# Optimization experiments

Hardware: AMD Instinct MI355X
Metric: run time of the kernel (lower is better)

Reference implementation:

```python
import math, functools
import jax, jax.numpy as jnp
from jax import lax
import numpy as np

D_MODEL = 1024
BATCH = 8
SEQ = 8192
DEPTH = 1
DEC_BATCH = 32
DEC_SEQ = 16
PAST_LEN = 4096

CHUNK = 64
EPS = 1e-6
SSD_HEADS = 16
SSD_HEAD_DIM = 64
D_SSM = SSD_HEADS * SSD_HEAD_DIM
SSD_GROUPS = 2
D_STATE = 128
CONV_W = 4
D_CONV = D_SSM + 2 * SSD_GROUPS * D_STATE
FOX_HEADS = 8
FOX_HEAD_DIM = 64
D_FOX = FOX_HEADS * FOX_HEAD_DIM
Q_BLOCK = 128
D_MIX = D_SSM + D_FOX
SPLIT_SIZES = (D_SSM, D_CONV, SSD_HEADS, D_FOX, D_FOX, D_FOX, FOX_HEADS)
D_IN_PROJ = sum(SPLIT_SIZES)
D_FF = 4 * D_MODEL


def rms_norm(x, g):
    xf = x.astype(jnp.float32)
    y = xf * lax.rsqrt(jnp.mean(xf * xf, axis=-1, keepdims=True) + EPS)
    return (y * g.astype(jnp.float32)).astype(x.dtype)


def split_proj(u):
    idx = [int(i) for i in np.cumsum(SPLIT_SIZES)[:-1]]
    return jnp.split(u, idx, axis=-1)


def causal_conv(xbc, conv_prev, conv_w, conv_b):
    L = xbc.shape[1]
    xp = jnp.concatenate([conv_prev.astype(xbc.dtype), xbc], axis=1)
    out = conv_b + sum(xp[:, k:k + L] * conv_w[k] for k in range(CONV_W))
    return jax.nn.silu(out), xp[:, -(CONV_W - 1):]


def ssd_scan(x, dt, A, Bm, Cm, state0):
    b, L, H, P = x.shape
    cl = min(CHUNK, L)
    nc = L // cl
    R = H // SSD_GROUPS

    def chunks(t):
        return jnp.moveaxis(t.reshape((b, nc, cl) + t.shape[2:]), 1, 0)

    xs = chunks(x.reshape(b, L, SSD_GROUPS, R, P) * dt.reshape(b, L, SSD_GROUPS, R)[..., None])
    dA = chunks((dt * A).reshape(b, L, SSD_GROUPS, R))
    Bs, Cs = chunks(Bm), chunks(Cm)
    mask = jnp.tril(jnp.ones((cl, cl), dtype=bool))[None, :, :, None, None]

    def step(state, inp):
        xc, dAc, Bc, Cc = inp
        acs = jnp.cumsum(dAc, axis=1)
        seg = acs[:, :, None] - acs[:, None, :]
        decay = jnp.exp(jnp.where(mask, seg, -jnp.inf))
        cb = jnp.einsum("blgn,bsgn->blsg", Cc, Bc)
        y_diag = jnp.einsum("blsg,blsgr,bsgrp->blgrp", cb, decay, xc)
        y_off = jnp.einsum("blgn,bgrpn,blgr->blgrp", Cc, state, jnp.exp(acs))
        tail = jnp.exp(acs[:, -1:] - acs)
        new_state = state * jnp.exp(acs[:, -1])[..., None, None] + jnp.einsum(
            "bsgn,bsgr,bsgrp->bgrpn", Bc, tail, xc)
        return new_state, y_diag + y_off

    final, ys = lax.scan(step, state0.reshape(b, SSD_GROUPS, R, P, D_STATE), (xs, dA, Bs, Cs))
    y = jnp.moveaxis(ys, 0, 1).reshape(b, L, H, P)
    return y, final.reshape(b, H, P, D_STATE)


def ssd_mixer(z, xbc, dt_raw, conv_prev, ssm_prev, conv_w, conv_b, dt_bias, A_log, D_skip, ssd_norm_w):
    b, L, _ = z.shape
    f32 = jnp.float32
    xbc_c, conv_state = causal_conv(xbc, conv_prev, conv_w, conv_b)
    xs, Bm, Cm = jnp.split(xbc_c.astype(f32), [D_SSM, D_SSM + SSD_GROUPS * D_STATE], axis=-1)
    dt = jax.nn.softplus(dt_raw.astype(f32) + dt_bias.astype(f32))
    A = -jnp.exp(A_log.astype(f32))
    x_h = xs.reshape(b, L, SSD_HEADS, SSD_HEAD_DIM)
    y, ssm_state = ssd_scan(x_h, dt, A,
                            Bm.reshape(b, L, SSD_GROUPS, D_STATE),
                            Cm.reshape(b, L, SSD_GROUPS, D_STATE),
                            ssm_prev.astype(f32))
    y = y + x_h * D_skip.astype(f32)[:, None]
    y = y.reshape(b, L, D_SSM) * jax.nn.silu(z.astype(f32))
    yg = y.reshape(b, L, SSD_GROUPS, D_SSM // SSD_GROUPS)
    yg = yg * lax.rsqrt(jnp.mean(yg * yg, axis=-1, keepdims=True) + EPS)
    y = yg.reshape(b, L, D_SSM) * ssd_norm_w.astype(f32)
    return y.astype(z.dtype), ssm_state, conv_state


def fox_project(q, k, v, f_raw, f_bias, q_norm_w, k_norm_w):
    b, L, _ = q.shape
    shp = (b, L, FOX_HEADS, FOX_HEAD_DIM)
    q = rms_norm(q.reshape(shp), q_norm_w)
    k = rms_norm(k.reshape(shp), k_norm_w)
    v = v.reshape(shp)
    logf = jax.nn.log_sigmoid(f_raw.astype(jnp.float32) + f_bias.astype(jnp.float32))
    return q, k, v, logf


def fox_attend(q, k, v, cq, ck, q_pos, k_pos):
    f32 = jnp.float32
    s = jnp.einsum("bthd,bshd->bhts", q.astype(f32), k.astype(f32)) * (FOX_HEAD_DIM ** -0.5)
    bias = jnp.transpose(cq, (0, 2, 1))[..., :, None] - jnp.transpose(ck, (0, 2, 1))[..., None, :]
    allowed = k_pos[None, :] <= q_pos[:, None]
    s = jnp.where(allowed, s + bias, -jnp.inf)
    p = jax.nn.softmax(s, axis=-1)
    return jnp.einsum("bhts,bshd->bthd", p, v.astype(f32))


def fox_prompt(q, k, v, logf):
    b, L, H, d = q.shape
    c = jnp.cumsum(logf, axis=1)
    nb = L // Q_BLOCK
    qb = jnp.moveaxis(q.reshape(b, nb, Q_BLOCK, H, d), 1, 0)
    cb = jnp.moveaxis(c.reshape(b, nb, Q_BLOCK, H), 1, 0)
    pos = jnp.arange(L)
    pb = pos.reshape(nb, Q_BLOCK)
    out = lax.map(lambda a: fox_attend(a[0], k, v, a[1], c, a[2], pos), (qb, cb, pb))
    return jnp.moveaxis(out, 0, 1).reshape(b, L, H * d)


def fox_sample(q, k, v, logf, cache_k, cache_v, cache_logf):
    b, T, H, d = q.shape
    past = cache_k.shape[1]
    k_all = jnp.concatenate([cache_k.astype(jnp.float32), k.astype(jnp.float32)], axis=1)
    v_all = jnp.concatenate([cache_v.astype(jnp.float32), v.astype(jnp.float32)], axis=1)
    c_all = jnp.cumsum(jnp.concatenate([cache_logf.astype(jnp.float32), logf], axis=1), axis=1)
    q_pos = past + jnp.arange(T)
    k_pos = jnp.arange(past + T)
    out = fox_attend(q, k_all, v_all, c_all[:, past:], c_all, q_pos, k_pos)
    return out.reshape(b, T, H * d)


def trunk_layer(x, conv_prev, ssm_prev, fox_fn, norm1_w, w_in, conv_w, conv_b, dt_bias, A_log,
                D_skip, ssd_norm_w, f_bias, q_norm_w, k_norm_w, w_out, norm2_w, w_up, w_down):
    h = rms_norm(x, norm1_w)
    u = jnp.einsum("bld,de->ble", h, w_in)
    z, xbc, dt_raw, q, k, v, f_raw = split_proj(u)
    y_ssd, ssm_state, conv_state = ssd_mixer(z, xbc, dt_raw, conv_prev, ssm_prev, conv_w, conv_b,
                                             dt_bias, A_log, D_skip, ssd_norm_w)
    q, k, v, logf = fox_project(q, k, v, f_raw, f_bias, q_norm_w, k_norm_w)
    y_fox = fox_fn(q, k, v, logf).astype(x.dtype)
    mix = jnp.concatenate([y_ssd, y_fox], axis=-1)
    x = x + jnp.einsum("ble,ed->bld", mix, w_out)
    h = rms_norm(x, norm2_w)
    x = x + jnp.einsum("blf,fd->bld", jnp.square(jax.nn.relu(jnp.einsum("bld,df->blf", h, w_up))), w_down)
    return x, (k, v, logf, ssm_state, conv_state)


def setup_inputs(seed: int = 0) -> dict:
    key = jax.random.key(seed)
    ks = jax.random.split(key, 24)
    f32 = jnp.float32

    def nrm(k, shape, scale=1.0):
        return scale * jax.random.normal(k, shape, f32)

    x_prompt = nrm(ks[0], (BATCH, SEQ, D_MODEL))
    x_sample = nrm(ks[1], (DEC_BATCH, DEC_SEQ, D_MODEL))
    cache_k = nrm(ks[2], (DEPTH, DEC_BATCH, PAST_LEN, FOX_HEADS, FOX_HEAD_DIM))
    cache_v = nrm(ks[3], (DEPTH, DEC_BATCH, PAST_LEN, FOX_HEADS, FOX_HEAD_DIM))
    cache_logf = jax.nn.log_sigmoid(2.5 + nrm(ks[4], (DEPTH, DEC_BATCH, PAST_LEN, FOX_HEADS)))
    state_ssm = nrm(ks[5], (DEPTH, DEC_BATCH, SSD_HEADS, SSD_HEAD_DIM, D_STATE), 0.1)
    state_conv = nrm(ks[6], (DEPTH, DEC_BATCH, CONV_W - 1, D_CONV))
    norm1_w = 1.0 + nrm(ks[7], (DEPTH, D_MODEL), 0.01)
    w_in = nrm(ks[8], (DEPTH, D_MODEL, D_IN_PROJ), D_MODEL ** -0.5)
    conv_w = nrm(ks[9], (DEPTH, CONV_W, D_CONV), CONV_W ** -0.5)
    conv_b = nrm(ks[10], (DEPTH, D_CONV), 0.01)
    dt_init = jnp.exp(jax.random.uniform(ks[11], (DEPTH, SSD_HEADS), f32, math.log(1e-3), math.log(1e-1)))
    dt_bias = dt_init + jnp.log(-jnp.expm1(-dt_init))
    A_log = jnp.log(jax.random.uniform(ks[12], (DEPTH, SSD_HEADS), f32, 1.0, 16.0))
    D_skip = 1.0 + nrm(ks[13], (DEPTH, SSD_HEADS), 0.01)
    ssd_norm_w = 1.0 + nrm(ks[14], (DEPTH, D_SSM), 0.01)
    f_bias = jax.random.uniform(ks[15], (DEPTH, FOX_HEADS), f32, 1.0, 4.0)
    q_norm_w = 1.0 + nrm(ks[16], (DEPTH, FOX_HEAD_DIM), 0.01)
    k_norm_w = 1.0 + nrm(ks[17], (DEPTH, FOX_HEAD_DIM), 0.01)
    w_out = nrm(ks[18], (DEPTH, D_MIX, D_MODEL), D_MIX ** -0.5)
    norm2_w = 1.0 + nrm(ks[19], (DEPTH, D_MODEL), 0.01)
    w_up = nrm(ks[20], (DEPTH, D_MODEL, D_FF), D_MODEL ** -0.5)
    w_down = nrm(ks[21], (DEPTH, D_FF, D_MODEL), D_FF ** -0.5)
    return {"x_prompt": x_prompt, "x_sample": x_sample, "cache_k": cache_k, "cache_v": cache_v,
            "cache_logf": cache_logf, "state_ssm": state_ssm, "state_conv": state_conv,
            "norm1_w": norm1_w, "w_in": w_in, "conv_w": conv_w, "conv_b": conv_b, "dt_bias": dt_bias,
            "A_log": A_log, "D_skip": D_skip, "ssd_norm_w": ssd_norm_w, "f_bias": f_bias,
            "q_norm_w": q_norm_w, "k_norm_w": k_norm_w, "w_out": w_out, "norm2_w": norm2_w,
            "w_up": w_up, "w_down": w_down}


def reference(x_prompt, x_sample, cache_k, cache_v, cache_logf, state_ssm, state_conv,
              norm1_w, w_in, conv_w, conv_b, dt_bias, A_log, D_skip, ssd_norm_w, f_bias,
              q_norm_w, k_norm_w, w_out, norm2_w, w_up, w_down):
    b_p = x_prompt.shape[0]
    y_prompt, y_sample = x_prompt, x_sample
    p_states, s_states = [], []
    for l in range(DEPTH):
        wl = (norm1_w[l], w_in[l], conv_w[l], conv_b[l], dt_bias[l], A_log[l], D_skip[l],
              ssd_norm_w[l], f_bias[l], q_norm_w[l], k_norm_w[l], w_out[l], norm2_w[l], w_up[l], w_down[l])
        conv0 = jnp.zeros((b_p, CONV_W - 1, D_CONV), x_prompt.dtype)
        ssm0 = jnp.zeros((b_p, SSD_HEADS, SSD_HEAD_DIM, D_STATE), jnp.float32)
        y_prompt, st_p = trunk_layer(y_prompt, conv0, ssm0, fox_prompt, *wl)
        p_states.append(st_p)
        fox_fn = functools.partial(fox_sample, cache_k=cache_k[l], cache_v=cache_v[l], cache_logf=cache_logf[l])
        y_sample, st_s = trunk_layer(y_sample, state_conv[l], state_ssm[l], fox_fn, *wl)
        s_states.append(st_s)
    p_k = jnp.stack([s[0] for s in p_states])
    p_v = jnp.stack([s[1] for s in p_states])
    p_logf = jnp.stack([s[2] for s in p_states])
    p_ssm = jnp.stack([s[3] for s in p_states])
    p_conv = jnp.stack([s[4] for s in p_states])
    s_k = jnp.stack([s[0] for s in s_states])
    s_v = jnp.stack([s[1] for s in s_states])
    s_logf = jnp.stack([s[2] for s in s_states])
    s_ssm = jnp.stack([s[3] for s in s_states])
    s_conv = jnp.stack([s[4] for s in s_states])
    return (y_prompt, y_sample, p_k, p_v, p_logf, p_ssm, p_conv, s_k, s_v, s_logf, s_ssm, s_conv)
```

## Files before the change

kernel.hip:

```cpp
#include <hip/hip_runtime.h>
#include <hip/hip_cooperative_groups.h>
#include <hip/hip_bf16.h>
#include <cstdio>
#include <cstdint>
#include <cmath>
namespace cg = cooperative_groups;

constexpr int DMODEL = 1024, PSEQ = 8192, PB = 8, MP = PB * PSEQ  , SBATCH = 32, SSEQ = 16, MS = SBATCH * SSEQ  , MT = MP + MS  ;
constexpr int PAST = 4096, NIN = 4352  , DFF = 4096, DMIX = 1536, DCONV = 1536;
constexpr float EPSN = 1e-6f, L2E = 1.4426950408889634f;
constexpr size_t O_Y = 0, O_PK = 67633152, O_PV = 101187584, O_PLF = 134742016, O_PSSM = 135266304, O_PCONV = 136314880, O_SK = 136351744, O_SV = 136613888,
                 O_SLF = 136876032, O_SSSM = 136880128, O_SCONV = 141074432, O_END = 141221888;
constexpr size_t MiB = 1u << 20;
constexpr size_t WS_CTR = 1120 * 1024, WS_SS1 = 0, WS_GSS = 512 * 1024, WS_DAT = 1088 * 1024, WS_CP = 2 * MiB, WS_WIN = 4 * MiB, WS_WOUT = WS_WIN + 8704 * 1024, WS_WUP = WS_WOUT + 3 * MiB, WS_WDN = WS_WUP + 8 * MiB;
constexpr size_t WS_XN = 32 * MiB, WS_DT = 161 * MiB, WS_SL = 166 * MiB, WS_ZS = 294 * MiB, WS_XBC = 423 * MiB, WS_QB = 617 * MiB, WS_KB = 682 * MiB, WS_VB = 747 * MiB, WS_MIX = 812 * MiB,
                 WS_H = 294 * MiB, WS_HIST = 1006 * MiB, WS_GSSP = 1012 * MiB, WS_SS1P = 1014 * MiB, WS_END = 1019 * MiB;
static_assert(WS_WDN + 8 * MiB <= WS_XN && WS_XN + (size_t)MT * 1024 * 2 <= WS_DT && WS_DT + (size_t)MT * 64 <= WS_SL && WS_SL + 128 * MiB <= WS_ZS, "ws map 1");
static_assert(WS_ZS + (size_t)MT * 2048 <= WS_XBC && WS_XBC + (size_t)(MT + 64) * 3072 <= WS_QB && WS_QB + (size_t)MT * 1024 <= WS_KB && WS_KB + (size_t)MT * 1024 <= WS_VB && WS_VB + (size_t)MT * 1024 <= WS_MIX, "ws map 2");
static_assert(WS_MIX + (size_t)MT * 3072 <= WS_END && WS_H + (size_t)MT * 8192 <= WS_MIX, "ws map 3");

typedef unsigned short bf16_t;
typedef short bf16x8 __attribute__((ext_vector_type(8)));
typedef float f32x4 __attribute__((ext_vector_type(4)));
typedef float f32x16 __attribute__((ext_vector_type(16)));
typedef unsigned u32x4 __attribute__((ext_vector_type(4)));
typedef unsigned u32x2 __attribute__((ext_vector_type(2)));
typedef float f32x2_t_ __attribute__((ext_vector_type(2)));
typedef __bf16 bf16x2_t_ __attribute__((ext_vector_type(2)));
__device__ __forceinline__ unsigned cvtpk(float lo, float hi) { f32x2_t_ v = {lo, hi}; bf16x2_t_ b = __builtin_convertvector(v, bf16x2_t_); return __builtin_bit_cast(unsigned, b); }
__device__ __forceinline__ float bf2f(unsigned u16) { return __uint_as_float(u16 << 16); }
__device__ __forceinline__ float silu_f(float v) { return v * __builtin_amdgcn_rcpf(1.0f + __expf(-v)); }
__device__ __forceinline__ float softplus_f(float v) { return v > 20.f ? v : log1pf(__expf(v)); }
__device__ __forceinline__ float logsigmoid_f(float v) { return fminf(v, 0.f) - log1pf(__expf(-fabsf(v))); }
__device__ __forceinline__ int crow_(int r, int hi) { return (r & 3) + 8 * (r >> 2) + 4 * hi; }
__device__ __forceinline__ void gatomic_add(float* p, float v) { (void)__builtin_amdgcn_global_atomic_fadd_f32((__attribute__((address_space(1))) float*)p, v); }
namespace pg8 {
#define PG8_LAS __attribute__((address_space(3)))
typedef unsigned short bf16_t;
typedef short bf16x8 __attribute__((ext_vector_type(8)));
typedef float f32x4 __attribute__((ext_vector_type(4)));
typedef unsigned u32x4 __attribute__((ext_vector_type(4)));
constexpr int BM = 256, BK = 64, HALF = 128, HTB = HALF * BK * 2  , STAGE_BYTES = 8 * HTB, NXCD = 8, WGM = 8;

__host__ __device__ __forceinline__ int lds_byte(int r, int c) { const int st = (r >> 4) * 2 + (c >> 5), rr = r & 15, cc = c & 31, ob = rr * 64 + cc * 2; return st * 1024 + (ob ^ (((ob >> 9) & 1) << 5)); }
__host__ __device__ __forceinline__ void stage_rc(int b, int& R, int& C) { const int st = b / 1024, sb = b % 1024, swz = sb ^ (((sb >> 9) & 1) << 5); R = (st >> 1) * 16 + swz / 64; C = (st & 1) * 32 + (swz % 64) / 2; }
__host__ __device__ __forceinline__ int perm32(int rho) { const int n = rho >> 4, i = rho & 15; return 8 * (i >> 2) + 4 * n + (i & 3); }

struct Unit { int pm, pn, k0; };
struct Gemm { const bf16_t* A; const bf16_t* Bt; int M, N, K, nt; };

struct StaticOrder {
    int nM, nN, nwg, G, c;
    __host__ __device__ void init(int M, int N, int G_, int c_) { nM = M / BM; nN = N / BM; nwg = nM * nN; G = G_; c = c_; }
    __host__ __device__ bool next(int i, Unit& u) const {
        const long L = (long)i * G + c; if (L >= nwg) return false;
        int wgid = (int)L; { const int q = nwg / NXCD, r = nwg % NXCD, xcd = wgid % NXCD, off = wgid / NXCD; wgid = (xcd < r ? xcd * (q + 1) : r * (q + 1) + (xcd - r) * q) + off; }
        const int nig = WGM * nN, gid = wgid / nig, fm = gid * WGM, gsz = (nM - fm) < WGM ? (nM - fm) : WGM;
        u.pm = fm + ((wgid % nig) % gsz); u.pn = (wgid % nig) / gsz; u.k0 = 0; return true;
    }
    __device__ __forceinline__ void a_ready(const Unit&) const {}
    __device__ __forceinline__ void done(const Unit&) const {}
};

struct ListOrder {
    int G, c, count, ntiles, pm0, npn, ksplit;
    __device__ __forceinline__ bool next(int i, Unit& u) const { const int L = i * G + c; if (L >= count) return false; const int tile = L % ntiles, ks = L / ntiles; u.pm = pm0 + tile / npn; u.pn = tile % npn; u.k0 = ks * ksplit; return true; }
    __device__ __forceinline__ void a_ready(const Unit&) const {}
    __device__ __forceinline__ void done(const Unit&) const {}
};

__device__ __forceinline__ void st_bf16x8(bf16_t* p, f32x4 a, f32x4 b) { u32x4 w; w.x = cvtpk(a[0], a[1]); w.y = cvtpk(a[2], a[3]); w.z = cvtpk(b[0], b[1]); w.w = cvtpk(b[2], b[3]); *(u32x4*)p = w; }
struct EpiIn {
    static constexpr bool PERM = true, AFTER_DRAIN = false, KHOOK = false;
    bf16_t *Zs, *XBC, *Qb, *Kb, *Vb; float* DT; float* out; const float *dt_bias, *f_bias, *qw, *kw; bf16_t* HIST;
    __device__ __forceinline__ void operator()(const f32x4 (&acc)[2][2][4][2], const Unit& u, int wr, int wc, int fr, int fq) const {
        const int pn = u.pn; const int lc = pn * 256 + wc * 64 + fq * 8;
        if (pn < 10) {
#pragma unroll
            for (int ai = 0; ai < 2; ++ai)
#pragma unroll
                for (int m = 0; m < 4; ++m) { const int row = u.pm * BM + ai * HALF + wr * 64 + m * 16 + fr;
#pragma unroll
                    for (int bj = 0; bj < 2; ++bj) { f32x4 v0 = acc[ai][bj][m][0], v1 = acc[ai][bj][m][1];
                        if (pn < 4) {
#pragma unroll
                            for (int e = 0; e < 4; ++e) { v0[e] = silu_f(v0[e]); v1[e] = silu_f(v1[e]); }
                            st_bf16x8(Zs + row * 1024 + lc + 32 * bj, v0, v1);
                        } else { const int c = lc - 1024 + 32 * bj;
                            st_bf16x8(XBC + row * 1536 + c, v0, v1);
                            if (row < MP && (row & 127) >= 125) st_bf16x8(HIST + ((row >> 7) * 3 + ((row & 127) - 125)) * DCONV + c, v0, v1);
                            float* cs = nullptr;
                            if (row < MP) { const int t = (int)(row & (PSEQ - 1)); if (t >= PSEQ - 3) cs = out + O_PCONV + ((row >> 13) * 3 + (t - (PSEQ - 3))) * DCONV + c; }
                            else { const int sr = (int)(row - MP), t = sr & 15; if (t >= 13) cs = out + O_SCONV + ((sr >> 4) * 3 + (t - 13)) * DCONV + c; }
                            if (cs) { *(f32x4*)cs = v0; *(f32x4*)(cs + 4) = v1; } } } }
        } else if (pn < 14) {
            const bool isq = pn < 12; const float* w = isq ? qw : kw; const int hcol = lc - (isq ? 2560 : 3072);
#pragma unroll
            for (int ai = 0; ai < 2; ++ai)
#pragma unroll
                for (int m = 0; m < 4; ++m) { const int row = u.pm * BM + ai * HALF + wr * 64 + m * 16 + fr; float ss = 0.f;
#pragma unroll
                    for (int bj = 0; bj < 2; ++bj)
#pragma unroll
                        for (int n = 0; n < 2; ++n) { const f32x4 x = acc[ai][bj][m][n]; ss += (x[0] * x[0] + x[1] * x[1]) + (x[2] * x[2] + x[3] * x[3]); }
                    ss += __shfl_xor(ss, 16); ss += __shfl_xor(ss, 32);
                    const float rs = rsqrtf(ss * (1.0f / 64.0f) + EPSN); const float rq = isq ? rs * (0.125f * L2E) : rs;
#pragma unroll
                    for (int bj = 0; bj < 2; ++bj) { const f32x4 o0 = acc[ai][bj][m][0] * *(const f32x4*)(w + 32 * bj + 8 * fq), o1 = acc[ai][bj][m][1] * *(const f32x4*)(w + 32 * bj + 8 * fq + 4);
                        st_bf16x8((isq ? Qb : Kb) + row * 512 + hcol + 32 * bj, o0 * rq, o1 * rq);
                        if (!isq) { float* kp = (row < MP ? out + O_PK + row * 512 : out + O_SK + (row - MP) * 512) + hcol + 32 * bj; *(f32x4*)kp = o0 * rs; *(f32x4*)(kp + 4) = o1 * rs; } } }
        } else if (pn < 16) {
            const int hcol = lc - 3584;
#pragma unroll
            for (int ai = 0; ai < 2; ++ai)
#pragma unroll
                for (int m = 0; m < 4; ++m) { const int row = u.pm * BM + ai * HALF + wr * 64 + m * 16 + fr;
#pragma unroll
                    for (int bj = 0; bj < 2; ++bj) { const f32x4 v0 = acc[ai][bj][m][0], v1 = acc[ai][bj][m][1];
                        st_bf16x8(Vb + row * 512 + hcol + 32 * bj, v0, v1);
                        float* vp = (row < MP ? out + O_PV + row * 512 : out + O_SV + (row - MP) * 512) + hcol + 32 * bj; *(f32x4*)vp = v0; *(f32x4*)(vp + 4) = v1; } }
        } else {
            if (wc == 0 && fq < 3) {
                const f32x4 b0 = fq < 2 ? *(const f32x4*)(dt_bias + 8 * fq) : *(const f32x4*)(f_bias), b1 = fq < 2 ? *(const f32x4*)(dt_bias + 8 * fq + 4) : *(const f32x4*)(f_bias + 4);
#pragma unroll
                for (int ai = 0; ai < 2; ++ai)
#pragma unroll
                    for (int m = 0; m < 4; ++m) { const int row = u.pm * BM + ai * HALF + wr * 64 + m * 16 + fr;
                        f32x4 v0 = acc[ai][0][m][0] + b0, v1 = acc[ai][0][m][1] + b1;
                        if (fq < 2) {
#pragma unroll
                            for (int e = 0; e < 4; ++e) { v0[e] = softplus_f(v0[e]); v1[e] = softplus_f(v1[e]); }
                            float* dp = DT + row * 16 + 8 * fq; *(f32x4*)dp = v0; *(f32x4*)(dp + 4) = v1;
                        } else {
#pragma unroll
                            for (int e = 0; e < 4; ++e) { v0[e] = logsigmoid_f(v0[e]); v1[e] = logsigmoid_f(v1[e]); }
                            float* lp = (row < MP ? out + O_PLF + row * 8 : out + O_SLF + (row - MP) * 8); *(f32x4*)lp = v0; *(f32x4*)(lp + 4) = v1; } }
            }
        }
    }
};
struct EpiOut {
    static constexpr bool PERM = true, AFTER_DRAIN = false, KHOOK = true;
    const float *xp, *xs; float* Y; bf16_t* X1b; float* SS1; const float* GSS;
    __device__ __forceinline__ void khook(f32x4 (&acc)[2][2][4][2], const Unit& u, int t, int wr, int fr) const {
#pragma unroll
        for (int ai = 0; ai < 2; ++ai)
#pragma unroll
            for (int m = 0; m < 4; ++m) { const int row = u.pm * BM + ai * HALF + wr * 64 + m * 16 + fr;
                const f32x4 gp = *(const f32x4*)(GSS + (unsigned)(row * 4)); const float g0 = gp[0] + gp[1], g1 = gp[2] + gp[3];
                const float r0 = rsqrtf(g0 * (1.0f / 512.0f) + EPSN), r1 = rsqrtf(g1 * (1.0f / 512.0f) + EPSN);
                const float f = (t == 8) ? r0 / r1 : r1;
#pragma unroll
                for (int bj = 0; bj < 2; ++bj)
#pragma unroll
                    for (int n = 0; n < 2; ++n) acc[ai][bj][m][n] *= f; }
    }
    __device__ __forceinline__ void operator()(const f32x4 (&acc)[2][2][4][2], const Unit& u, int wr, int wc, int fr, int fq) const {
        const int col0 = u.pn * BM + wc * 32 + 8 * fq; float ssv[8];
#pragma unroll
        for (int ai = 0; ai < 2; ++ai)
#pragma unroll
            for (int m = 0; m < 4; ++m) { const int row = u.pm * BM + ai * HALF + wr * 64 + m * 16 + fr;
                const float* xr = row < MP ? xp + row * 1024 : xs + (row - MP) * 1024; float ss = 0.f;
#pragma unroll
                for (int bj = 0; bj < 2; ++bj) { const int c = col0 + bj * HALF;
                    const f32x4 o0 = *(const f32x4*)(xr + c) + acc[ai][bj][m][0], o1 = *(const f32x4*)(xr + c + 4) + acc[ai][bj][m][1];
                    *(f32x4*)(Y + row * 1024 + c) = o0; *(f32x4*)(Y + row * 1024 + c + 4) = o1; st_bf16x8(X1b + row * 1024 + c, o0, o1);
// ... 604 lines not shown
struct Ptrs { const float* cache_k; const float* cache_v; const float* cache_logf; const bf16_t* Qb; const bf16_t* Kb; const bf16_t* Vb; const float* out; bf16_t* Mix; };
__device__ __forceinline__ void unit(const Ptrs& P, unsigned char* lds, int b, int h) {
    int tid_ = threadIdx.x; asm volatile("" : "+v"(tid_));
    const int tid = tid_, lane = tid & 63, wid = __builtin_amdgcn_readfirstlane(tid >> 6), r32 = lane & 31, hi = lane >> 5;
    float* cL = (float*)(lds + L_C); float* mW = (float*)(lds + L_M); float* lW = (float*)(lds + L_L); float* OW = (float*)(lds + L_O); float* wtot = (float*)(lds + L_SCAN);
    constexpr int NK = PAST + SSEQ;
    {
        float v[16]; float run = 0.f; const int s0 = 16 * tid;
#pragma unroll
        for (int i = 0; i < 16; ++i) v[i] = 0.f;
        if (tid < PAST / 16) { const float* lp = P.cache_logf + ((size_t)b * PAST + s0) * 8 + h;
#pragma unroll
            for (int i = 0; i < 16; ++i) v[i] = lp[i * 8];
        } else if (tid == PAST / 16) { const float* lp = P.out + O_SLF + ((size_t)b * 16) * 8 + h;
#pragma unroll
            for (int i = 0; i < 16; ++i) v[i] = lp[i * 8];
        }
#pragma unroll
        for (int i = 0; i < 16; ++i) run += v[i];
        float inc = run;
#pragma unroll
        for (int o = 1; o < 64; o <<= 1) { const float t = __shfl_up(inc, o); if (lane >= o) inc += t; }
        if (lane == 63) wtot[wid] = inc;
        __syncthreads();
        float off = inc - run;
        for (int w = 0; w < wid; ++w) off += wtot[w];
#pragma unroll
        for (int i = 0; i < 16; ++i) { off += v[i]; const int s = s0 + i; if (s < NK + 16) cL[s] = off * L2E; }
        __syncthreads();
    }
    const int q = r32 & 15; const long qrow = (long)MP + b * 16 + q;
    bf16x8 qf[4];
#pragma unroll
    for (int ks = 0; ks < 4; ++ks) qf[ks] = *(const bf16x8*)(P.Qb + qrow * 512 + h * 64 + 16 * ks + 8 * hi);
    const float cq = cL[PAST + q];
    float m = -1e30f, l = 0.f; f32x16 o[2]; o[0] = f32x16{}; o[1] = f32x16{};
    int tile0;
    { const float c0 = cL[PAST]; const int t1 = lane, t2 = lane + 64;
      const bool s1 = (c0 - cL[32 * t1 + 31]) < -(64.0f * L2E), s2 = (c0 - cL[32 * t2 + 31]) < -(64.0f * L2E);
      tile0 = __builtin_amdgcn_readfirstlane(__builtin_popcountll(__ballot(s1)) + __builtin_popcountll(__ballot(s2))); }
    for (int tile = tile0 + wid; tile < 129; tile += 8) {
        const int key0 = 32 * tile; const bool isnew = tile == 128;
        bf16x8 kf[4];
        if (!isnew) { const float* kp = P.cache_k + (((size_t)b * PAST + key0 + r32) * 8 + h) * 64 + 8 * hi;
#pragma unroll
            for (int ks = 0; ks < 4; ++ks) { const f32x4 a = *(const f32x4*)(kp + 16 * ks), c = *(const f32x4*)(kp + 16 * ks + 4);
                const u32x4 w = {cvtpk(a[0], a[1]), cvtpk(a[2], a[3]), cvtpk(c[0], c[1]), cvtpk(c[2], c[3])}; kf[ks] = __builtin_bit_cast(bf16x8, w); }
        } else {
#pragma unroll
            for (int ks = 0; ks < 4; ++ks) kf[ks] = *(const bf16x8*)(P.Kb + ((long)MP + b * 16 + (r32 & 15)) * 512 + h * 64 + 16 * ks + 8 * hi);
        }
        float vall[2][2][8];
        if (!isnew) {
#pragma unroll
            for (int db = 0; db < 2; ++db)
#pragma unroll
                for (int s2 = 0; s2 < 2; ++s2)
#pragma unroll
                    for (int j = 0; j < 8; ++j) { const int kv = crow_(8 * s2 + j, hi); vall[db][s2][j] = P.cache_v[(((size_t)b * PAST + key0 + kv) * 8 + h) * 64 + 32 * db + r32]; }
        } else {
#pragma unroll
            for (int db = 0; db < 2; ++db)
#pragma unroll
                for (int s2 = 0; s2 < 2; ++s2)
#pragma unroll
                    for (int j = 0; j < 8; ++j) { const int kv = crow_(8 * s2 + j, hi); vall[db][s2][j] = bf2f(P.Vb[((long)MP + b * 16 + (kv & 15)) * 512 + h * 64 + 32 * db + r32]) * (kv < 16 ? 1.f : 0.f); }
        }
        f32x16 s = f32x16{};
#pragma unroll
        for (int ks = 0; ks < 4; ++ks) s = MFMA32(kf[ks], qf[ks], s);
        float mt = -1e30f;
#pragma unroll
        for (int q4 = 0; q4 < 4; ++q4) { const f32x4 c4 = *(const f32x4*)(cL + key0 + 8 * q4 + 4 * hi);
#pragma unroll
            for (int e = 0; e < 4; ++e) { const int r = 4 * q4 + e; const int kv = 8 * q4 + 4 * hi + e; float x = s[r] + (cq - c4[e]);
                if (isnew && (kv >= 16 || kv > q)) x = -1e30f;
                s[r] = x; mt = fmaxf(mt, x); } }
        mt = fmaxf(mt, __shfl_xor(mt, 32));
        const float mn = fmaxf(m, mt), alpha = __builtin_amdgcn_exp2f(m - mn); m = mn;
        float ls = 0.f;
#pragma unroll
        for (int r = 0; r < 16; ++r) { const float p = __builtin_amdgcn_exp2f(s[r] - mn); s[r] = p; ls += p; }
        l = l * alpha + ls;
#pragma unroll
        for (int db = 0; db < 2; ++db) o[db] *= alpha;
        bf16x8 pf[2];
#pragma unroll
        for (int s2 = 0; s2 < 2; ++s2) { const u32x4 w = {cvtpk(s[8 * s2], s[8 * s2 + 1]), cvtpk(s[8 * s2 + 2], s[8 * s2 + 3]), cvtpk(s[8 * s2 + 4], s[8 * s2 + 5]), cvtpk(s[8 * s2 + 6], s[8 * s2 + 7])}; pf[s2] = __builtin_bit_cast(bf16x8, w); }
#pragma unroll
        for (int db = 0; db < 2; ++db)
#pragma unroll
            for (int s2 = 0; s2 < 2; ++s2) { const float* vv = vall[db][s2];
                const u32x4 w = {cvtpk(vv[0], vv[1]), cvtpk(vv[2], vv[3]), cvtpk(vv[4], vv[5]), cvtpk(vv[6], vv[7])};
                o[db] = MFMA32(__builtin_bit_cast(bf16x8, w), pf[s2], o[db]); }
    }
    l += __shfl_xor(l, 32);
    if (r32 < 16) { if (hi == 0) { mW[wid * 16 + r32] = m; lW[wid * 16 + r32] = l; }
#pragma unroll
        for (int db = 0; db < 2; ++db)
#pragma unroll
            for (int r = 0; r < 16; ++r) OW[(wid * 64 + 32 * db + crow_(r, hi)) * OPITCH + r32] = o[db][r]; }
    __syncthreads();
#pragma unroll
    for (int it = 0; it < 2; ++it) { const int idx = tid + 512 * it, d = idx & 63, qq = idx >> 6;
        float M = -1e30f;
#pragma unroll
        for (int w = 0; w < 8; ++w) M = fmaxf(M, mW[w * 16 + qq]);
        float L = 0.f, acc = 0.f;
#pragma unroll
        for (int w = 0; w < 8; ++w) { const float f = __builtin_amdgcn_exp2f(mW[w * 16 + qq] - M); L += lW[w * 16 + qq] * f; acc += OW[(w * 64 + d) * OPITCH + qq] * f; }
        P.Mix[((long)MP + b * 16 + qq) * DMIX + 1024 + h * 64 + d] = (bf16_t)(cvtpk(acc / L, 0.f) & 0xffffu); }
    __syncthreads();
}
}

constexpr int NWAVES = 8, LDS_BYTES = 147456;
#define LAS __attribute__((address_space(3)))
struct Args {
    const float *x_prompt, *x_sample, *cache_k, *cache_v, *cache_logf, *state_ssm, *state_conv, *norm1_w, *w_in, *conv_w, *conv_b, *dt_bias, *A_log, *D_skip, *ssd_norm_w, *f_bias,
                *q_norm_w, *k_norm_w, *w_out, *norm2_w, *w_up, *w_down;
    float* out; unsigned char* ws;
};
__device__ __forceinline__ unsigned pk2(float lo, float hi) { return cvtpk(lo, hi); }
template <int MAP> __device__ __forceinline__ void transpose_item(const float* W, int K, int Nsrc, int Nphys, bf16_t* WT, const float* ksc, int ksc_n, float* scr, int item, int lane) {
    const int nblk = Nphys / 32, kb = item / nblk, nb = item % nblk, k0 = 64 * kb, n0 = 32 * nb;
    const int n = n0 + (lane & 31); int src = n;
    if (MAP == 1) { const int L = (n & ~255) + ((n >> 5) & 3) * 64 + ((n >> 7) & 1) * 32 + (n & 31);
        if (L < 2560) src = L; else if (L < 4096) src = L + 16; else if (L < 4112) src = 2560 + (L - 4096); else if (L < 4120) src = L; else src = -1; }
#pragma unroll
    for (int i = 0; i < 32; ++i) { const int kk = 2 * i + (lane >> 5); float v = (src >= 0) ? W[(size_t)(k0 + kk) * Nsrc + src] : 0.f; if (ksc && (k0 + kk) < ksc_n) v *= ksc[k0 + kk]; scr[kk * 33 + (lane & 31)] = v; }
    asm volatile("s_waitcnt lgkmcnt(0)" ::: "memory");
    const int c = lane & 7;
#pragma unroll
    for (int j = 0; j < 4; ++j) { const int nn = (lane >> 3) + 8 * j; const float* s = scr + (8 * c) * 33 + nn;
        u32x4 o; o.x = pk2(s[0 * 33], s[1 * 33]); o.y = pk2(s[2 * 33], s[3 * 33]); o.z = pk2(s[4 * 33], s[5 * 33]); o.w = pk2(s[6 * 33], s[7 * 33]);
        *(u32x4*)(WT + (size_t)(n0 + nn) * K + k0 + 8 * c) = o; }
    asm volatile("s_waitcnt lgkmcnt(0)" ::: "memory");
}
__device__ __forceinline__ float wave_sum(float v) {
#pragma unroll
    for (int o = 1; o < 64; o <<= 1) v += __shfl_xor(v, o);
    return v;
}
__device__ __forceinline__ void rms_row_to_bf16(const float* xrow, bf16_t* orow, int lane) {
    const f32x4* xr = (const f32x4*)xrow + lane; f32x4 v[4]; float s = 0.f;
#pragma unroll
    for (int j = 0; j < 4; ++j) { v[j] = xr[64 * j]; s += (v[j][0] * v[j][0] + v[j][1] * v[j][1]) + (v[j][2] * v[j][2] + v[j][3] * v[j][3]); }
    const float rs = rsqrtf(wave_sum(s) * (1.0f / 1024.0f) + EPSN);
    u32x2* o8 = (u32x2*)orow + lane;
#pragma unroll
    for (int j = 0; j < 4; ++j) o8[64 * j] = (u32x2){pk2(v[j][0] * rs, v[j][1] * rs), pk2(v[j][2] * rs, v[j][3] * rs)};
}

template <int PH> __device__ __forceinline__ void run_phase(const Args& a, unsigned char* lds) {
    int tid_ = threadIdx.x; asm volatile("" : "+v"(tid_));
    const int tid = tid_, lane = tid & 63, wave = __builtin_amdgcn_readfirstlane(tid >> 6);
    int G_ = gridDim.x, bx_ = blockIdx.x; asm volatile("" : "+s"(G_), "+s"(bx_));
    const int G = G_, bx = bx_;
    unsigned char* ws = a.ws; float* out = a.out;
    float* SS1 = (float*)(ws + WS_SS1P); float* GSS = (float*)(ws + WS_GSSP); float* DAT = (float*)(ws + WS_DAT); float* CP = (float*)(ws + WS_CP);
    bf16_t* WinT = (bf16_t*)(ws + WS_WIN); bf16_t* WoutT = (bf16_t*)(ws + WS_WOUT); bf16_t* WupT = (bf16_t*)(ws + WS_WUP); bf16_t* WdnT = (bf16_t*)(ws + WS_WDN);
    bf16_t* XN = (bf16_t*)(ws + WS_XN); float* DT = (float*)(ws + WS_DT); float* SL = (float*)(ws + WS_SL); bf16_t* Zs = (bf16_t*)(ws + WS_ZS); bf16_t* XBC = (bf16_t*)(ws + WS_XBC);
    bf16_t* Qb = (bf16_t*)(ws + WS_QB); bf16_t* Kb = (bf16_t*)(ws + WS_KB); bf16_t* Vb = (bf16_t*)(ws + WS_VB); bf16_t* Mix = (bf16_t*)(ws + WS_MIX); bf16_t* Hb = (bf16_t*)(ws + WS_H);
    (void)tid; (void)lane; (void)wave; (void)SS1; (void)GSS; (void)DAT; (void)CP; (void)WinT; (void)WoutT; (void)WupT; (void)WdnT; (void)XN; (void)DT; (void)SL; (void)Zs; (void)XBC; (void)Qb; (void)Kb; (void)Vb; (void)Mix; (void)Hb; (void)out;
    if constexpr (PH == 0) {
    {
        float* scr = (float*)(lds + wave * 16384);
        const int gw = bx * NWAVES + wave, NGW = G * NWAVES;
        constexpr int I_IN = (1024 / 64) * (NIN / 32), I_OUT = (1536 / 64) * (1024 / 32), I_UP = (1024 / 64) * (4096 / 32), I_DN = (4096 / 64) * (1024 / 32);
        for (int it = gw; it < I_IN + I_OUT + I_UP + I_DN; it += NGW) {
            int r = it;
            if (r < I_IN) { transpose_item<1>(a.w_in, 1024, 4120, NIN, WinT, a.norm1_w, 1024, scr, r, lane); continue; } r -= I_IN;
            if (r < I_OUT) { transpose_item<0>(a.w_out, 1536, 1024, 1024, WoutT, a.ssd_norm_w, 1024, scr, r, lane); continue; } r -= I_OUT;
            if (r < I_UP) { transpose_item<0>(a.w_up, 1024, 4096, 4096, WupT, a.norm2_w, 1024, scr, r, lane); continue; } r -= I_UP;
            transpose_item<0>(a.w_down, 4096, 1024, 1024, WdnT, nullptr, 0, scr, r, lane);
        }
        for (int m0 = gw; m0 < MT; m0 += 4 * NGW) {
            f32x4 v[4][4]; float s[4];
#pragma unroll
            for (int r = 0; r < 4; ++r) { const int m = m0 + r * NGW; const int mc = m < MT ? m : MT - 1;
                const f32x4* xr = (const f32x4*)(mc < MP ? a.x_prompt + (size_t)mc * 1024 : a.x_sample + (size_t)(mc - MP) * 1024) + lane; s[r] = 0.f;
#pragma unroll
                for (int j = 0; j < 4; ++j) { v[r][j] = xr[64 * j]; } }
#pragma unroll
            for (int r = 0; r < 4; ++r) {
#pragma unroll
                for (int j = 0; j < 4; ++j) s[r] += (v[r][j][0] * v[r][j][0] + v[r][j][1] * v[r][j][1]) + (v[r][j][2] * v[r][j][2] + v[r][j][3] * v[r][j][3]);
                const float rs = rsqrtf(wave_sum(s[r]) * (1.0f / 1024.0f) + EPSN); const int m = m0 + r * NGW;
                if (m < MT) { u32x2* o8 = (u32x2*)(XN + (size_t)m * 1024) + lane;
#pragma unroll
                    for (int j = 0; j < 4; ++j) o8[64 * j] = (u32x2){pk2(v[r][j][0] * rs, v[r][j][1] * rs), pk2(v[r][j][2] * rs, v[r][j][3] * rs)}; } }
        }
        if (bx == 0 && tid < 64) ((unsigned*)(ws + WS_CTR))[tid] = 0u;
    }
    }
    if constexpr (PH == 1) {
    {
        pg8::Gemm g{XN, WinT, MT, NIN, 1024, 0}; pg8::StaticOrder S; S.init(MT, NIN, G, bx);
        pg8::EpiIn E{Zs, XBC, Qb, Kb, Vb, DT, out, a.dt_bias, a.f_bias, a.q_norm_w, a.k_norm_w, (bf16_t*)(ws + WS_HIST)};
        pg8::gemm_phase<pg8::EpiIn, pg8::StaticOrder, true, true>((PG8_LAS unsigned char*)lds, g, S, E);
    }
    }
    if constexpr (PH == 9) {
    {
        const bf16_t* HIST = (const bf16_t*)(ws + WS_HIST);
        constexpr int NSEG = MP / 128, NPAIR = DCONV / 2, NTASK = (NSEG + SBATCH) * NPAIR;
        for (int task = bx * 512 + tid; task < NTASK; task += G * 512) {
            const int seg = task / NPAIR, col = 2 * (task - seg * NPAIR);
            float w0[4], w1[4];
#pragma unroll
            for (int k = 0; k < 4; ++k) { w0[k] = a.conv_w[k * DCONV + col]; w1[k] = a.conv_w[k * DCONV + col + 1]; }
            const float b0 = a.conv_b[col], b1 = a.conv_b[col + 1];
            float a3 = 0.f, c3 = 0.f, a2 = 0.f, c2 = 0.f, a1 = 0.f, c1 = 0.f; int row0, n;
            if (seg < NSEG) { row0 = seg * 128; n = 128;
                if (seg & 63) { const bf16_t* hp = HIST + (unsigned)((seg - 1) * 3 * DCONV + col);
                    const unsigned u3 = *(const unsigned*)hp, u2 = *(const unsigned*)(hp + DCONV), u1 = *(const unsigned*)(hp + 2 * DCONV);
                    a3 = bf2f(u3 & 0xffffu); c3 = bf2f(u3 >> 16); a2 = bf2f(u2 & 0xffffu); c2 = bf2f(u2 >> 16); a1 = bf2f(u1 & 0xffffu); c1 = bf2f(u1 >> 16); }
            } else { const int s = seg - NSEG; row0 = MP + s * 16; n = 16; const float* hp = a.state_conv + (unsigned)(s * 3 * DCONV + col);
                a3 = hp[0]; c3 = hp[1]; a2 = hp[DCONV]; c2 = hp[DCONV + 1]; a1 = hp[2 * DCONV]; c1 = hp[2 * DCONV + 1]; }
            bf16_t* xp = XBC + (unsigned)(row0 * DCONV + col);
            for (int i0 = 0; i0 < n; i0 += 16) {
                unsigned uu[16];
#pragma unroll
                for (int i = 0; i < 16; ++i) uu[i] = *(const unsigned*)(xp + (i0 + i) * DCONV);
#pragma unroll
                for (int i = 0; i < 16; ++i) { const float a0 = bf2f(uu[i] & 0xffffu), c0 = bf2f(uu[i] >> 16);
                    const float o0 = silu_f(b0 + w0[0] * a3 + w0[1] * a2 + w0[2] * a1 + w0[3] * a0), o1 = silu_f(b1 + w1[0] * c3 + w1[1] * c2 + w1[2] * c1 + w1[3] * c0);
                    *(unsigned*)(xp + (i0 + i) * DCONV) = cvtpk(o0, o1);
                    a3 = a2; c3 = c2; a2 = a1; c2 = c1; a1 = a0; c1 = c0; }
            }
        }
        sattn::Ptrs Q{a.cache_k, a.cache_v, a.cache_logf, Qb, Kb, Vb, out, Mix};
        for (int u = G - 1 - bx; u < SBATCH * 8; u += G) sattn::unit(Q, lds, u >> 3, u & 7);
    }
    }
    if constexpr (PH == 12) {
    {
        if (G >= 128) { const f32x4* part = (const f32x4*)(ws + WS_MIX); f32x4* y = (f32x4*)(out + O_Y + (size_t)MP * 1024);
            for (int i = bx * 512 + tid; i < MS * 1024 / 4; i += G * 512) { f32x4 s = y[i];
#pragma unroll
                for (int k = 0; k < 16; ++k) s += part[(size_t)k * (MS * 1024 / 4) + i];
                y[i] = s; } }
    }
    }
    if constexpr (PH == 10) {
    {
        const int ks = bx >> 3;
        pg8::Gemm g2{Hb + ks * 256, WdnT + ks * 256, MT, 1024, DFF, 4}; pg8::ListOrder S2{G, bx, G >= 128 ? 128 : 0, 8, MP / 256, 4, 0};
        pg8::EpiDownPartial E2{(float*)(ws + WS_MIX) + (size_t)ks * (MS * 1024)};
        pg8::gemm_phase<pg8::EpiDownPartial, pg8::ListOrder, true, true>((PG8_LAS unsigned char*)lds, g2, S2, E2);
    }
    }
    if constexpr (PH == 11) {
    {
        {
            pg8::Gemm g{Mix, WoutT, MT, 1024, DMIX, 0}; pg8::ListOrder S{G, bx, 8, 8, MP / 256, 4, 0};
            pg8::EpiOut E{a.x_prompt, a.x_sample, out + O_Y, XN, SS1, GSS};
            pg8::gemm_phase<pg8::EpiOut, pg8::ListOrder, true, true>((PG8_LAS unsigned char*)lds, g, S, E);
        }
    }
    }
    if constexpr (PH == 2) {
    {
        ssd::Ptrs P{XBC, Zs, DT, a.conv_w, a.conv_b, a.A_log, a.D_skip, a.state_conv, a.state_ssm, SL, DAT, GSS, Mix, out};
        for (int u = bx; u < PB * 32 * 4; u += G) ssd::unit<0>(P, lds, u >> 7, (u >> 2) & 31, u & 3);
        for (int u = bx; u < SBATCH * 4; u += G) ssd::unit<2>(P, lds, u >> 2, 0, u & 3);
    }
    }
    if constexpr (PH == 3) {
    {
        for (int item = bx * 512 + tid; item < PB * 16 * 8192; item += G * 512) {
            const int bh = item >> 13, b = bh >> 4, h = bh & 15, e = item & 8191; float s = 0.f;
            float* sp = SL + ((size_t)(b * 32 * 16 + h)) * 8192 + e; const float* dp = DAT + b * 32 * 16 + h; float loc[32], dec[32];
#pragma unroll
            for (int blk = 0; blk < 32; ++blk) { loc[blk] = sp[(size_t)blk * 16 * 8192]; dec[blk] = dp[blk * 16]; }
#pragma unroll
            for (int blk = 0; blk < 32; ++blk) { sp[(size_t)blk * 16 * 8192] = s; s = s * __expf(dec[blk]) + loc[blk]; } }
        float* wtot = (float*)lds;
        for (int bh = bx; bh < PB * 8; bh += G) { const int b = bh >> 3, h = bh & 7;
            float v[16]; float run = 0.f; const int s0 = 16 * tid;
#pragma unroll
            for (int i = 0; i < 16; ++i) { v[i] = out[O_PLF + ((size_t)b * PSEQ + s0 + i) * 8 + h]; run += v[i]; }
            float inc = run;
#pragma unroll
            for (int o = 1; o < 64; o <<= 1) { const float t = __shfl_up(inc, o); if (lane >= o) inc += t; }
            __syncthreads();
            if (lane == 63) wtot[wave] = inc;
            __syncthreads();
            float off = inc - run;
            for (int w = 0; w < wave; ++w) off += wtot[w];
#pragma unroll
            for (int i = 0; i < 16; ++i) { off += v[i]; CP[(size_t)bh * PSEQ + s0 + i] = off * L2E; } }
    }
    }
    if constexpr (PH == 4) {
    {
        ssd::Ptrs P{XBC, Zs, DT, a.conv_w, a.conv_b, a.A_log, a.D_skip, a.state_conv, a.state_ssm, SL, DAT, GSS, Mix, out};
        for (int u = bx; u < PB * 32 * 4; u += G) ssd::unit<1>(P, lds, u >> 7, (u >> 2) & 31, u & 3);
    }
    }
    if constexpr (PH == 8) {
    {
        const attn_body::bf16* Qa = (const attn_body::bf16*)Qb; const attn_body::bf16* Ka = (const attn_body::bf16*)Kb; const attn_body::bf16* Va = (const attn_body::bf16*)Vb;
        attn_body::bf16* Oa = (attn_body::bf16*)(Mix + 1024);
        unsigned* ctr = (unsigned*)(ws + WS_CTR); int* slot = (int*)(lds + 147000);
        for (;;) {
            if (tid == 0) *slot = (int)atomicAdd(ctr, 1u);
            __syncthreads();
            const int u = *slot;
            __syncthreads();
            if (u >= PB * 8 * 32) break;
            const int qb = 31 - (u >> 6), bh = u & 63;
            attn_body::attn_unit<8>(bh >> 3, bh & 7, qb, Qa, Ka, Va, Oa, CP, (char*)lds);
        }
    }
    }
    if constexpr (PH == 5) {
    {
        pg8::Gemm g{Mix, WoutT, MP, 1024, DMIX, 0}; pg8::StaticOrder S; S.init(MP, 1024, G, bx);
        pg8::EpiOut E{a.x_prompt, a.x_sample, out + O_Y, XN, SS1, GSS};
        pg8::gemm_phase<pg8::EpiOut, pg8::StaticOrder, true, true>((PG8_LAS unsigned char*)lds, g, S, E);
    }
    }
    if constexpr (PH == 6) {
    {
        pg8::Gemm g{XN, WupT, MT, DFF, 1024, 0}; pg8::StaticOrder S; S.init(MT, DFF, G, bx);
        pg8::EpiUp E{SS1, Hb};
        pg8::gemm_phase<pg8::EpiUp, pg8::StaticOrder, true, true>((PG8_LAS unsigned char*)lds, g, S, E);
    }
    }
    if constexpr (PH == 7) {
    {
        const int Mrows = G >= 128 ? MP : MT;
        pg8::Gemm g{Hb, WdnT, Mrows, 1024, DFF, 0}; pg8::StaticOrder S; S.init(Mrows, 1024, G, bx);
        pg8::EpiDown E{out + O_Y};
        pg8::gemm_phase<pg8::EpiDown, pg8::StaticOrder, true, true>((PG8_LAS unsigned char*)lds, g, S, E);
    }
    }
}
template <int PH> __global__ void __launch_bounds__(NWAVES * 64, 2) phase_kernel(Args a) {
    extern __shared__ __attribute__((aligned(16))) unsigned char lds[];
    run_phase<PH>(a, lds);
}
#ifndef ONE_LAUNCH
#define ONE_LAUNCH 1
#endif
#if ONE_LAUNCH
#define RUN_PHASE(k) do { const __attribute__((address_space(4))) Args* p_ = (const __attribute__((address_space(4))) Args*)__builtin_amdgcn_kernarg_segment_ptr(); asm volatile("" : "+s"(p_)); Args la_; { const __attribute__((address_space(4))) unsigned long long* q_ = (const __attribute__((address_space(4))) unsigned long long*)p_; unsigned long long* d_ = (unsigned long long*)&la_; _Pragma("unroll") for (int i_ = 0; i_ < (int)(sizeof(Args) / 8); ++i_) d_[i_] = q_[i_]; } run_phase<k>(la_, lds); } while (0)
__global__ void __launch_bounds__(NWAVES * 64, 2) fwd_megakernel(Args a) {
    extern __shared__ __attribute__((aligned(16))) unsigned char lds[];
    cg::grid_group grid = cg::this_grid();
    RUN_PHASE(0); grid.sync();
    RUN_PHASE(1); grid.sync();
    RUN_PHASE(9); grid.sync();
    RUN_PHASE(2); grid.sync();
    RUN_PHASE(3); grid.sync();
    RUN_PHASE(4); __syncthreads(); RUN_PHASE(11); __syncthreads(); RUN_PHASE(8); grid.sync();
    RUN_PHASE(5); grid.sync();
    RUN_PHASE(6); grid.sync();
    RUN_PHASE(7); __syncthreads(); RUN_PHASE(10); grid.sync();
    RUN_PHASE(12);
}
#endif
extern "C" void kernel_launch(void* const* d_in, const int* in_sizes, int n_in, void* d_out, int out_size, void* d_ws, size_t ws_size, hipStream_t stream) {
    static int grid = 0;
    if (grid == 0) {
        if (n_in != 22 || (size_t)out_size != O_END || ws_size < WS_END) { fprintf(stderr, "kernel_launch: unexpected shapes: n_in %d out %d ws %zu (need %zu)\n", n_in, out_size, ws_size, (size_t)WS_END); grid = -1; return; }
        int dev = 0, cus = 0, per_cu = 0;
        (void)hipGetDevice(&dev); (void)hipDeviceGetAttribute(&cus, hipDeviceAttributeMultiprocessorCount, dev);
        bool okattr = true;
#if ONE_LAUNCH
        okattr = hipFuncSetAttribute((const void*)fwd_megakernel, hipFuncAttributeMaxDynamicSharedMemorySize, LDS_BYTES) == hipSuccess;
#endif
#if !ONE_LAUNCH
        okattr = okattr && hipFuncSetAttribute((const void*)phase_kernel<0>, hipFuncAttributeMaxDynamicSharedMemorySize, LDS_BYTES) == hipSuccess && hipFuncSetAttribute((const void*)phase_kernel<1>, hipFuncAttributeMaxDynamicSharedMemorySize, LDS_BYTES) == hipSuccess
              && hipFuncSetAttribute((const void*)phase_kernel<2>, hipFuncAttributeMaxDynamicSharedMemorySize, LDS_BYTES) == hipSuccess && hipFuncSetAttribute((const void*)phase_kernel<3>, hipFuncAttributeMaxDynamicSharedMemorySize, LDS_BYTES) == hipSuccess
              && hipFuncSetAttribute((const void*)phase_kernel<4>, hipFuncAttributeMaxDynamicSharedMemorySize, LDS_BYTES) == hipSuccess && hipFuncSetAttribute((const void*)phase_kernel<5>, hipFuncAttributeMaxDynamicSharedMemorySize, LDS_BYTES) == hipSuccess
              && hipFuncSetAttribute((const void*)phase_kernel<6>, hipFuncAttributeMaxDynamicSharedMemorySize, LDS_BYTES) == hipSuccess && hipFuncSetAttribute((const void*)phase_kernel<7>, hipFuncAttributeMaxDynamicSharedMemorySize, LDS_BYTES) == hipSuccess && hipFuncSetAttribute((const void*)phase_kernel<8>, hipFuncAttributeMaxDynamicSharedMemorySize, LDS_BYTES) == hipSuccess && hipFuncSetAttribute((const void*)phase_kernel<9>, hipFuncAttributeMaxDynamicSharedMemorySize, LDS_BYTES) == hipSuccess && hipFuncSetAttribute((const void*)phase_kernel<10>, hipFuncAttributeMaxDynamicSharedMemorySize, LDS_BYTES) == hipSuccess && hipFuncSetAttribute((const void*)phase_kernel<11>, hipFuncAttributeMaxDynamicSharedMemorySize, LDS_BYTES) == hipSuccess && hipFuncSetAttribute((const void*)phase_kernel<12>, hipFuncAttributeMaxDynamicSharedMemorySize, LDS_BYTES) == hipSuccess;
#endif
        if (!okattr) { fprintf(stderr, "kernel_launch: hipFuncSetAttribute failed\n"); grid = -1; return; }
        (void)hipGetLastError();
        grid = cus;
    }
    if (grid < 0) return;
    Args a{};
    a.x_prompt = (const float*)d_in[0]; a.x_sample = (const float*)d_in[1]; a.cache_k = (const float*)d_in[2]; a.cache_v = (const float*)d_in[3]; a.cache_logf = (const float*)d_in[4];
    a.state_ssm = (const float*)d_in[5]; a.state_conv = (const float*)d_in[6]; a.norm1_w = (const float*)d_in[7]; a.w_in = (const float*)d_in[8]; a.conv_w = (const float*)d_in[9];
    a.conv_b = (const float*)d_in[10]; a.dt_bias = (const float*)d_in[11]; a.A_log = (const float*)d_in[12]; a.D_skip = (const float*)d_in[13]; a.ssd_norm_w = (const float*)d_in[14];
    a.f_bias = (const float*)d_in[15]; a.q_norm_w = (const float*)d_in[16]; a.k_norm_w = (const float*)d_in[17]; a.w_out = (const float*)d_in[18]; a.norm2_w = (const float*)d_in[19];
    a.w_up = (const float*)d_in[20]; a.w_down = (const float*)d_in[21]; a.out = (float*)d_out; a.ws = (unsigned char*)d_ws;
#if ONE_LAUNCH
    void* args[] = {&a};
    hipError_t e = hipLaunchCooperativeKernel((const void*)fwd_megakernel, dim3(grid), dim3(NWAVES * 64), args, LDS_BYTES, stream);
    if (e != hipSuccess) fprintf(stderr, "kernel_launch: cooperative launch failed: %s (grid %d)\n", hipGetErrorString(e), grid);
#else
    hipLaunchKernelGGL(phase_kernel<0>, dim3(grid), dim3(NWAVES * 64), LDS_BYTES, stream, a);
    hipLaunchKernelGGL(phase_kernel<1>, dim3(grid), dim3(NWAVES * 64), LDS_BYTES, stream, a);
    hipLaunchKernelGGL(phase_kernel<9>, dim3(grid), dim3(NWAVES * 64), LDS_BYTES, stream, a);
    hipLaunchKernelGGL(phase_kernel<2>, dim3(grid), dim3(NWAVES * 64), LDS_BYTES, stream, a);
    hipLaunchKernelGGL(phase_kernel<3>, dim3(grid), dim3(NWAVES * 64), LDS_BYTES, stream, a);
    hipLaunchKernelGGL(phase_kernel<4>, dim3(grid), dim3(NWAVES * 64), LDS_BYTES, stream, a);
    hipLaunchKernelGGL(phase_kernel<11>, dim3(grid), dim3(NWAVES * 64), LDS_BYTES, stream, a);
    hipLaunchKernelGGL(phase_kernel<8>, dim3(grid), dim3(NWAVES * 64), LDS_BYTES, stream, a);
    hipLaunchKernelGGL(phase_kernel<5>, dim3(grid), dim3(NWAVES * 64), LDS_BYTES, stream, a);
    hipLaunchKernelGGL(phase_kernel<6>, dim3(grid), dim3(NWAVES * 64), LDS_BYTES, stream, a);
    hipLaunchKernelGGL(phase_kernel<7>, dim3(grid), dim3(NWAVES * 64), LDS_BYTES, stream, a);
    hipLaunchKernelGGL(phase_kernel<10>, dim3(grid), dim3(NWAVES * 64), LDS_BYTES, stream, a);
    hipLaunchKernelGGL(phase_kernel<12>, dim3(grid), dim3(NWAVES * 64), LDS_BYTES, stream, a);
#endif
}
```

Measured before the change: 3.098 ms.

## Replace cooperative grid.sync with hierarchical per-XCD atomic barrier

Adds a two-level software grid barrier: blocks first count arrivals on a per-XCD counter, then one leader per XCD joins a top-level counter, and the waiting blocks spin on per-XCD generation words. Eight of the nine grid.sync calls between phases are replaced with this barrier to cut the cross-die atomic traffic of the flat cooperative barrier. It adds a workspace memset per launch, spin-timeout logic, and relies on reading the XCC id hardware register and on relaxed atomics plus fences for correct memory ordering.

```diff
diff --git a/kernel.hip b/kernel.hip
--- a/kernel.hip
+++ b/kernel.hip
@@ -12,7 +12,7 @@
 constexpr size_t O_Y = 0, O_PK = 67633152, O_PV = 101187584, O_PLF = 134742016, O_PSSM = 135266304, O_PCONV = 136314880, O_SK = 136351744, O_SV = 136613888,
                  O_SLF = 136876032, O_SSSM = 136880128, O_SCONV = 141074432, O_END = 141221888;
 constexpr size_t MiB = 1u << 20;
-constexpr size_t WS_CTR = 1120 * 1024, WS_SS1 = 0, WS_GSS = 512 * 1024, WS_DAT = 1088 * 1024, WS_CP = 2 * MiB, WS_WIN = 4 * MiB, WS_WOUT = WS_WIN + 8704 * 1024, WS_WUP = WS_WOUT + 3 * MiB, WS_WDN = WS_WUP + 8 * MiB;
+constexpr size_t WS_BARW = 1152 * 1024, WS_CTR = 1120 * 1024, WS_SS1 = 0, WS_GSS = 512 * 1024, WS_DAT = 1088 * 1024, WS_CP = 2 * MiB, WS_WIN = 4 * MiB, WS_WOUT = WS_WIN + 8704 * 1024, WS_WUP = WS_WOUT + 3 * MiB, WS_WDN = WS_WUP + 8 * MiB;
 constexpr size_t WS_XN = 32 * MiB, WS_DT = 161 * MiB, WS_SL = 166 * MiB, WS_ZS = 294 * MiB, WS_XBC = 423 * MiB, WS_QB = 617 * MiB, WS_KB = 682 * MiB, WS_VB = 747 * MiB, WS_MIX = 812 * MiB,
                  WS_H = 294 * MiB, WS_HIST = 1006 * MiB, WS_GSSP = 1012 * MiB, WS_SS1P = 1014 * MiB, WS_END = 1019 * MiB;
 static_assert(WS_WDN + 8 * MiB <= WS_XN && WS_XN + (size_t)MT * 1024 * 2 <= WS_DT && WS_DT + (size_t)MT * 64 <= WS_SL && WS_SL + 128 * MiB <= WS_ZS, "ws map 1");
@@ -923,6 +923,74 @@
     for (int j = 0; j < 4; ++j) o8[64 * j] = (u32x2){pk2(v[j][0] * rs, v[j][1] * rs), pk2(v[j][2] * rs, v[j][3] * rs)};
 }
 
+#define XB_TMO      128
+#define XB_XCNT(j)  (256  + 64 * (j))
+#define XB_XSUB(j)  (1280 + 64 * (j))
+#define XB_XGEN(j)  (2304 + 64 * (j))
+#define XB_TOP      3328
+#define XB_TOPGEN   3392
+#define XCD_BAR_WORDS 3456
+#define XB_SPIN_CAP (1u << 18)
+
+__device__ __forceinline__ unsigned xb_ld(unsigned* p)              { return __hip_atomic_load(p, __ATOMIC_RELAXED, __HIP_MEMORY_SCOPE_AGENT); }
+__device__ __forceinline__ unsigned xb_add(unsigned* p, unsigned v) { return __hip_atomic_fetch_add(p, v, __ATOMIC_RELAXED, __HIP_MEMORY_SCOPE_AGENT); }
+__device__ __forceinline__ unsigned xb_xcc_id() { return (unsigned)__builtin_amdgcn_s_getreg((3 << 11) | 20) & 0xFu; }
+#define XB_SPIN(cond, bar) do { unsigned _sp = 0; while (cond) { __builtin_amdgcn_s_sleep(1); \
+    if ((++_sp & 255u) == 0u) { if (xb_ld(&(bar)[XB_TMO])) break; if (_sp > XB_SPIN_CAP) { atomicAdd(&(bar)[XB_TMO], 1u); break; } } } } while (0)
+
+struct XcdBarrier {
+    unsigned* bar; unsigned x;
+    volatile LAS unsigned* st;
+};
+
+__device__ __forceinline__ XcdBarrier xcd_barrier_post(unsigned* bar, volatile LAS unsigned* st) {
+    XcdBarrier b; b.bar = bar; b.x = xb_xcc_id(); b.st = st;
+    if (threadIdx.x == 0) (void)xb_add(&bar[XB_XCNT(b.x)], 1u);
+    return b;
+}
+__device__ __forceinline__ void xcd_barrier_complete(unsigned* bar, unsigned x, unsigned& nloc, unsigned& nx) {
+    const unsigned G = gridDim.x * gridDim.y * gridDim.z;
+    unsigned sum, cnt, mine, sp = 0u;
+    for (;;) {
+        sum = 0u; cnt = 0u; mine = 0u;
+#pragma unroll
+        for (unsigned j = 0; j < 16; ++j) { const unsigned c = xb_ld(&bar[XB_XCNT(j)]); sum += c; cnt += (c > 0u) ? 1u : 0u; mine = (j == x) ? c : mine; }
+        if (sum == G) break;
+        __builtin_amdgcn_s_sleep(1);
+        if ((++sp & 255u) == 0u) { if (xb_ld(&bar[XB_TMO])) break; if (sp > XB_SPIN_CAP) { atomicAdd(&bar[XB_TMO], 1u); break; } }
+    }
+    nloc = mine > 0u ? mine : 1u; nx = cnt > 0u ? cnt : 1u;
+}
+
+__device__ __forceinline__ void xcd_barrier(const XcdBarrier& b) {
+    asm volatile("s_waitcnt vmcnt(0)" ::: "memory");
+    __syncthreads();
+    if (threadIdx.x == 0) {
+        unsigned* bar = b.bar;
+        __builtin_amdgcn_s_waitcnt(0);
+        unsigned nloc = b.st[0], nx = b.st[1];
+        if (nloc == 0u) { xcd_barrier_complete(bar, b.x, nloc, nx); b.st[0] = nloc; b.st[1] = nx; }
+        const unsigned old = xb_add(&bar[XB_XSUB(b.x)], 1u);
+        const unsigned gen = old / nloc;
+        if (old + 1u == (gen + 1u) * nloc) {
+            __builtin_amdgcn_fence(__ATOMIC_RELEASE, "agent");
+            asm volatile("s_waitcnt vmcnt(0)" ::: "memory");
+            const unsigned og = xb_add(&bar[XB_TOP], 1u);
+            const unsigned tg = og / nx;
+            if (og + 1u == (tg + 1u) * nx) xb_add(&bar[XB_TOPGEN], 1u);
+            else XB_SPIN(xb_ld(&bar[XB_TOPGEN]) == tg, bar);
+            __builtin_amdgcn_fence(__ATOMIC_ACQUIRE, "agent");
+            xb_add(&bar[XB_XGEN(b.x)], 1u);
+            asm volatile("s_waitcnt vmcnt(0)" ::: "memory");
+        } else {
+            XB_SPIN(xb_ld(&bar[XB_XGEN(b.x)]) == gen, bar);
+            __builtin_amdgcn_fence(__ATOMIC_ACQUIRE, "agent");
+            asm volatile("s_waitcnt vmcnt(0)" ::: "memory");
+        }
+    }
+    __syncthreads();
+}
+
 template <int PH> __device__ __forceinline__ void run_phase(const Args& a, unsigned char* lds) {
     int tid_ = threadIdx.x; asm volatile("" : "+v"(tid_));
     const int tid = tid_, lane = tid & 63, wave = __builtin_amdgcn_readfirstlane(tid >> 6);
@@ -1121,15 +1189,20 @@
 __global__ void __launch_bounds__(NWAVES * 64, 2) fwd_megakernel(Args a) {
     extern __shared__ __attribute__((aligned(16))) unsigned char lds[];
     cg::grid_group grid = cg::this_grid();
+    if (threadIdx.x < 2) ((volatile LAS unsigned*)(lds + 147016))[threadIdx.x] = 0u;
+    __syncthreads();
+    XcdBarrier xbar;
+    { const __attribute__((address_space(4))) Args* p_ = (const __attribute__((address_space(4))) Args*)__builtin_amdgcn_kernarg_segment_ptr();
+      xbar = xcd_barrier_post((unsigned*)(p_->ws + WS_BARW), (volatile LAS unsigned*)(lds + 147016)); }
     RUN_PHASE(0); grid.sync();
-    RUN_PHASE(1); grid.sync();
-    RUN_PHASE(9); grid.sync();
-    RUN_PHASE(2); grid.sync();
-    RUN_PHASE(3); grid.sync();
-    RUN_PHASE(4); __syncthreads(); RUN_PHASE(11); __syncthreads(); RUN_PHASE(8); grid.sync();
-    RUN_PHASE(5); grid.sync();
-    RUN_PHASE(6); grid.sync();
-    RUN_PHASE(7); __syncthreads(); RUN_PHASE(10); grid.sync();
+    RUN_PHASE(1); xcd_barrier(xbar);
+    RUN_PHASE(9); xcd_barrier(xbar);
+    RUN_PHASE(2); xcd_barrier(xbar);
+    RUN_PHASE(3); xcd_barrier(xbar);
+    RUN_PHASE(4); __syncthreads(); RUN_PHASE(11); __syncthreads(); RUN_PHASE(8); xcd_barrier(xbar);
+    RUN_PHASE(5); xcd_barrier(xbar);
+    RUN_PHASE(6); xcd_barrier(xbar);
+    RUN_PHASE(7); __syncthreads(); RUN_PHASE(10); xcd_barrier(xbar);
     RUN_PHASE(12);
 }
 #endif
@@ -1161,6 +1234,7 @@
     a.f_bias = (const float*)d_in[15]; a.q_norm_w = (const float*)d_in[16]; a.k_norm_w = (const float*)d_in[17]; a.w_out = (const float*)d_in[18]; a.norm2_w = (const float*)d_in[19];
     a.w_up = (const float*)d_in[20]; a.w_down = (const float*)d_in[21]; a.out = (float*)d_out; a.ws = (unsigned char*)d_ws;
 #if ONE_LAUNCH
+    if (hipMemsetAsync((char*)d_ws + WS_BARW, 0, 16384, stream) != hipSuccess) { fprintf(stderr, "kernel_launch: hipMemsetAsync failed\n"); return; }
     void* args[] = {&a};
     hipError_t e = hipLaunchCooperativeKernel((const void*)fwd_megakernel, dim3(grid), dim3(NWAVES * 64), args, LDS_BYTES, stream);
     if (e != hipSuccess) fprintf(stderr, "kernel_launch: cooperative launch failed: %s (grid %d)\n", hipGetErrorString(e), grid);
```

Result: faster. 2.945 ms (-4.9%).
